# Kernel tuning notes

Measured on AMD Instinct MI355X. Metric: run time of the kernel, lower is better.

Reference implementation:

```python
import math
import jax, jax.numpy as jnp
from jax import lax
import numpy as np

D_MODEL = 2048
BATCH = 2
SEQ = 4096
DEPTH = 1

GRID_W = 64
CTX_LEN = 256
GLA_HEADS = 8
GLA_DK = 64
GLA_DV = 128
GLA_RANK = 16
GLA_TAU = 16.0
GLA_CHUNK = 64
DIFF_HEADS = 8
DIFF_DQK = 64
DIFF_DV = 128
D_FF = 5632
CONV_W = 3
Q_BLOCK = 128
ROPE_THETA = 10000.0
EPS = 1e-6

GLA_QK = GLA_HEADS * GLA_DK
GLA_V = GLA_HEADS * GLA_DV
DIFF_QK = DIFF_HEADS * 2 * DIFF_DQK
DIFF_V = DIFF_HEADS * DIFF_DV
IN_SIZES = [GLA_QK, GLA_QK, GLA_V, GLA_V, GLA_RANK, GLA_RANK, DIFF_QK, DIFF_QK, DIFF_V]
D_IN = sum(IN_SIZES)
IN_OFFSETS = [int(v) for v in np.cumsum(IN_SIZES)[:-1]]


def rms_norm(x, w):
    xf = x.astype(jnp.float32)
    y = xf * lax.rsqrt(jnp.mean(xf * xf, axis=-1, keepdims=True) + EPS)
    return (y * w.astype(jnp.float32)).astype(x.dtype)


def modulate(h, shift, scale):
    return h * (1.0 + scale) + shift


def to_heads(t, n, d):
    B, T, _ = t.shape
    return t.reshape(B, T, n, d).transpose(0, 2, 1, 3)


def from_heads(t):
    B, n, T, d = t.shape
    return t.transpose(0, 2, 1, 3).reshape(B, T, n * d)


def rope_axis(x, ang):
    half = x.shape[-1] // 2
    x1, x2 = x[..., :half], x[..., half:]
    cos = jnp.cos(ang).astype(x.dtype)
    sin = jnp.sin(ang).astype(x.dtype)
    return jnp.concatenate([x1 * cos - x2 * sin, x2 * cos + x1 * sin], axis=-1)


def rope_2d(x, ang_row, ang_col):
    r = x.shape[-1] // 2
    return jnp.concatenate([rope_axis(x[..., :r], ang_row), rope_axis(x[..., r:], ang_col)], axis=-1)


def gla_scan(q, k, v, log_a, s0):
    B, H, T, dk = q.shape
    dv = v.shape[-1]
    n = T // GLA_CHUNK

    def chunks(t):
        return jnp.moveaxis(t.astype(jnp.float32).reshape(B, H, n, GLA_CHUNK, t.shape[-1]), 2, 0)

    lower = jnp.tril(jnp.ones((GLA_CHUNK, GLA_CHUNK), dtype=bool))[:, :, None]

    def step(state, inp):
        qc, kc, vc, ac = inp
        b = jnp.cumsum(ac, axis=2)
        o_inter = jnp.einsum('bhid,bhde->bhie', qc * jnp.exp(b), state)
        rel = b[:, :, :, None, :] - b[:, :, None, :, :]
        decay = jnp.exp(jnp.where(lower, rel, -jnp.inf))
        scores = jnp.einsum('bhid,bhjd,bhijd->bhij', qc, kc, decay)
        o_intra = jnp.einsum('bhij,bhje->bhie', scores, vc)
        b_last = b[:, :, -1:, :]
        state = jnp.exp(b_last[:, :, 0, :])[..., None] * state + jnp.einsum(
            'bhjd,bhje->bhde', kc * jnp.exp(b_last - b), vc)
        return state, o_inter + o_intra

    s_final, o = lax.scan(step, s0.astype(jnp.float32), (chunks(q), chunks(k), chunks(v), chunks(log_a)))
    o = jnp.moveaxis(o, 0, 2).reshape(B, H, T, dv)
    return o.astype(v.dtype), s_final


def diff_softmax(q, k, v, lam):
    s = jnp.einsum('bhmqd,bhmkd->bhmqk', q, k).astype(jnp.float32) * (DIFF_DQK ** -0.5)
    p = jax.nn.softmax(s, axis=-1)
    a = p[:, :, 0] - lam * p[:, :, 1]
    return jnp.einsum('bhqk,bhkd->bhqd', a.astype(v.dtype), v)


def conv_ffn(h, w_up, conv_w, conv_b, w_down):
    u = h @ w_up
    T = u.shape[1]
    pad = CONV_W // 2
    up = jnp.pad(u, ((0, 0), (pad, pad), (0, 0)))
    u = sum(up[:, j:j + T] * conv_w[j] for j in range(CONV_W)) + conv_b
    gate, val = jnp.split(u, 2, axis=-1)
    return (jax.nn.silu(gate) * val) @ w_down


def hybrid_layer(x, ctx, c, c_ctx, w_ada, b_ada, norm1_w, w_in, w_a_up_f, b_a_f, w_a_up_b, b_a_b,
                 gla_onorm_w, diff_qnorm_w, diff_knorm_w, lambda_q1, lambda_k1, lambda_q2, lambda_k2,
                 diff_onorm_w, w_proj_gla, w_proj_diff, w_gate, b_gate, w_out, norm2_w, w_up, conv_w,
                 conv_b, w_down, ang_row, ang_col, lam_init, update_ctx):
    B, S, _ = x.shape
    sh1, sc1, g1, sh2, sc2, g2 = [m[:, None, :] for m in
                                  jnp.split(jax.nn.silu(c) @ w_ada + b_ada, 6, axis=-1)]
    sh1c, sc1c, g1c, sh2c, sc2c, g2c = jnp.split(jax.nn.silu(c_ctx) @ w_ada + b_ada, 6, axis=-1)

    h_l = modulate(rms_norm(x, norm1_w), sh1, sc1)
    h_c = modulate(rms_norm(ctx, norm1_w), sh1c, sc1c)
    gq_l, gk_l, gv_l, gr_l, gaf_l, gab_l, dq_l, dk_l, dv_l = jnp.split(h_l @ w_in, IN_OFFSETS, axis=-1)
    gq_c, gk_c, gv_c, gr_c, gaf_c, gab_c, dq_c, dk_c, dv_c = jnp.split(h_c @ w_in, IN_OFFSETS, axis=-1)

    def gla_heads(gq, gk, gv, gaf, gab):
        q = to_heads(gq, GLA_HEADS, GLA_DK) * (GLA_DK ** -0.5)
        k = to_heads(gk, GLA_HEADS, GLA_DK)
        v = to_heads(gv, GLA_HEADS, GLA_DV)
        la_f = to_heads(jax.nn.log_sigmoid((gaf @ w_a_up_f + b_a_f).astype(jnp.float32)) / GLA_TAU,
                        GLA_HEADS, GLA_DK)
        la_b = to_heads(jax.nn.log_sigmoid((gab @ w_a_up_b + b_a_b).astype(jnp.float32)) / GLA_TAU,
                        GLA_HEADS, GLA_DK)
        return q, k, v, la_f, la_b

    aq_l, ak_l, av_l, alf_l, alb_l = gla_heads(gq_l, gk_l, gv_l, gaf_l, gab_l)
    aq_c, ak_c, av_c, alf_c, alb_c = gla_heads(gq_c, gk_c, gv_c, gaf_c, gab_c)
    zeros = jnp.zeros((B, GLA_HEADS, GLA_DK, GLA_DV), jnp.float32)

    def flip(t):
        return jnp.flip(t, axis=2)

    o_cf, s_cf = gla_scan(aq_c, ak_c, av_c, alf_c, zeros)
    o_lf, _ = gla_scan(aq_l, ak_l, av_l, alf_l, s_cf)
    o_cb, s_cb = gla_scan(flip(aq_c), flip(ak_c), flip(av_c), flip(alb_c), zeros)
    o_lb, _ = gla_scan(flip(aq_l), flip(ak_l), flip(av_l), flip(alb_l), s_cb)

    def gla_out(o, r):
        return from_heads(rms_norm(o, gla_onorm_w)) * jax.nn.silu(r)

    def diff_qk(t, w):
        Bt, T, _ = t.shape
        t = t.reshape(Bt, T, DIFF_HEADS, 2, DIFF_DQK).transpose(0, 2, 3, 1, 4)
        return rms_norm(t, w)

    q_l = rope_2d(diff_qk(dq_l, diff_qnorm_w), ang_row, ang_col)
    k_l = rope_2d(diff_qk(dk_l, diff_knorm_w), ang_row, ang_col)
    k_c = diff_qk(dk_c, diff_knorm_w)
    v_l = to_heads(dv_l, DIFF_HEADS, DIFF_DV)
    v_c = to_heads(dv_c, DIFF_HEADS, DIFF_DV)
    lam = (jnp.exp(jnp.sum(lambda_q1.astype(jnp.float32) * lambda_k1.astype(jnp.float32)))
           - jnp.exp(jnp.sum(lambda_q2.astype(jnp.float32) * lambda_k2.astype(jnp.float32))) + lam_init)

    k_all = jnp.concatenate([k_c, k_l], axis=3)
    v_all = jnp.concatenate([v_c, v_l], axis=2)
    nb = S // Q_BLOCK
    q_blocks = jnp.moveaxis(q_l.reshape(B, DIFF_HEADS, 2, nb, Q_BLOCK, DIFF_DQK), 3, 0)
    o_diff = lax.map(lambda qb: diff_softmax(qb, k_all, v_all, lam), q_blocks)
    o_diff = jnp.moveaxis(o_diff, 0, 2).reshape(B, DIFF_HEADS, S, DIFF_DV)

    def diff_out(o):
        return from_heads(rms_norm(o, diff_onorm_w) * (1.0 - lam_init))

    def merge(h, ya, yb):
        g_a, g_b = jnp.split(jax.nn.sigmoid(h @ w_gate + b_gate), 2, axis=-1)
        return (g_a * (ya @ w_proj_gla) + g_b * (yb @ w_proj_diff)) @ w_out

    mix_l = merge(h_l, gla_out(o_lf + flip(o_lb), gr_l), diff_out(o_diff))
    x_new = x + g1 * mix_l
    h2_l = modulate(rms_norm(x_new, norm2_w), sh2, sc2)
    x_new = x_new + g2 * conv_ffn(h2_l, w_up, conv_w, conv_b, w_down)

    if update_ctx:
        q_c = diff_qk(dq_c, diff_qnorm_w)
        o_diff_c = diff_softmax(q_c, k_c, v_c, lam)
        mix_c = merge(h_c, gla_out(o_cf + flip(o_cb), gr_c), diff_out(o_diff_c))
        ctx = ctx + g1c * mix_c
        h2_c = modulate(rms_norm(ctx, norm2_w), sh2c, sc2c)
        ctx = ctx + g2c * conv_ffn(h2_c, w_up, conv_w, conv_b, w_down)
    return x_new, ctx


def setup_inputs(seed: int = 0) -> dict:
    key = jax.random.key(seed)
    ks = jax.random.split(key, 32)
    f32 = jnp.float32
    D = D_MODEL

    def nrm(k, shape, scale):
        return jax.random.normal(k, shape, f32) * scale

    def gain(k, shape):
        return 1.0 + 0.02 * jax.random.normal(k, shape, f32)

    return {
        "x": nrm(ks[0], (BATCH, SEQ, D), 1.0),
        "c": nrm(ks[1], (BATCH, D), 1.0),
        "ctx": nrm(ks[2], (BATCH, CTX_LEN, D), 1.0),
        "c_ctx": nrm(ks[3], (D,), 1.0),
        "w_ada": nrm(ks[4], (DEPTH, D, 6 * D), D ** -0.5),
        "b_ada": nrm(ks[5], (DEPTH, 6 * D), 0.01),
        "norm1_w": gain(ks[6], (DEPTH, D)),
        "w_in": nrm(ks[7], (DEPTH, D, D_IN), D ** -0.5),
        "w_a_up_f": nrm(ks[8], (DEPTH, GLA_RANK, GLA_QK), GLA_RANK ** -0.5),
        "b_a_f": 1.0 + nrm(ks[9], (DEPTH, GLA_QK), 0.1),
        "w_a_up_b": nrm(ks[10], (DEPTH, GLA_RANK, GLA_QK), GLA_RANK ** -0.5),
        "b_a_b": 1.0 + nrm(ks[11], (DEPTH, GLA_QK), 0.1),
        "gla_onorm_w": gain(ks[12], (DEPTH, GLA_DV)),
        "diff_qnorm_w": gain(ks[13], (DEPTH, DIFF_DQK)),
        "diff_knorm_w": gain(ks[14], (DEPTH, DIFF_DQK)),
        "lambda_q1": nrm(ks[15], (DEPTH, DIFF_DQK), 0.1),
        "lambda_k1": nrm(ks[16], (DEPTH, DIFF_DQK), 0.1),
        "lambda_q2": nrm(ks[17], (DEPTH, DIFF_DQK), 0.1),
        "lambda_k2": nrm(ks[18], (DEPTH, DIFF_DQK), 0.1),
        "diff_onorm_w": gain(ks[19], (DEPTH, DIFF_DV)),
        "w_proj_gla": nrm(ks[20], (DEPTH, GLA_V, D), GLA_V ** -0.5),
        "w_proj_diff": nrm(ks[21], (DEPTH, DIFF_V, D), DIFF_V ** -0.5),
        "w_gate": nrm(ks[22], (DEPTH, D, 2 * D), D ** -0.5),
        "b_gate": nrm(ks[23], (DEPTH, 2 * D), 0.01),
        "w_out": nrm(ks[24], (DEPTH, D, D), D ** -0.5),
        "norm2_w": gain(ks[25], (DEPTH, D)),
        "w_up": nrm(ks[26], (DEPTH, D, 2 * D_FF), D ** -0.5),
        "conv_w": nrm(ks[27], (DEPTH, CONV_W, 2 * D_FF), CONV_W ** -0.5),
        "conv_b": nrm(ks[28], (DEPTH, 2 * D_FF), 0.01),
        "w_down": nrm(ks[29], (DEPTH, D_FF, D), D_FF ** -0.5),
    }


def reference(x, c, ctx, c_ctx, w_ada, b_ada, norm1_w, w_in, w_a_up_f, b_a_f, w_a_up_b, b_a_b,
              gla_onorm_w, diff_qnorm_w, diff_knorm_w, lambda_q1, lambda_k1, lambda_q2, lambda_k2,
              diff_onorm_w, w_proj_gla, w_proj_diff, w_gate, b_gate, w_out, norm2_w, w_up, conv_w,
              conv_b, w_down):
    S = x.shape[1]
    ROWS = S // GRID_W
    pos_row = jnp.repeat(jnp.arange(ROWS), GRID_W).astype(jnp.float32)
    pos_col = jnp.tile(jnp.arange(GRID_W), ROWS).astype(jnp.float32)
    n_freq = DIFF_DQK // 4
    inv_freq = ROPE_THETA ** (-jnp.arange(n_freq, dtype=jnp.float32) / n_freq)
    ang_row = pos_row[:, None] * inv_freq
    ang_col = pos_col[:, None] * inv_freq
    for i in range(DEPTH):
        lam_init = 0.8 - 0.6 * math.exp(-0.3 * i)
        x, ctx = hybrid_layer(
            x, ctx, c, c_ctx, w_ada[i], b_ada[i], norm1_w[i], w_in[i], w_a_up_f[i], b_a_f[i],
            w_a_up_b[i], b_a_b[i], gla_onorm_w[i], diff_qnorm_w[i], diff_knorm_w[i], lambda_q1[i],
# ... rest of the reference not shown
```

## Files before the change

kernel.hip:

```cpp
#include <hip/hip_runtime.h>
#include <hip/hip_cooperative_groups.h>
#include <cstdio>
#include <cstdint>
namespace cg = cooperative_groups;
namespace pg8 {
#define PG8_LAS __attribute__((address_space(3)))
typedef unsigned short bf16_t;
typedef short bf16x8 __attribute__((ext_vector_type(8)));
typedef float f32x4 __attribute__((ext_vector_type(4)));
typedef unsigned u32x4 __attribute__((ext_vector_type(4)));
constexpr int BM = 256, BK = 64, HALF = 128, HTB = HALF * BK * 2  , STAGE_BYTES = 8 * HTB, NXCD = 8, WGM = 8;

__host__ __device__ __forceinline__ int lds_byte(int r, int c) { const int st = (r >> 4) * 2 + (c >> 5), rr = r & 15, cc = c & 31, ob = rr * 64 + cc * 2; return st * 1024 + (ob ^ (((ob >> 9) & 1) << 5)); }
__host__ __device__ __forceinline__ void stage_rc(int b, int& R, int& C) { const int st = b / 1024, sb = b % 1024, swz = sb ^ (((sb >> 9) & 1) << 5); R = (st >> 1) * 16 + swz / 64; C = (st & 1) * 32 + (swz % 64) / 2; }
__host__ __device__ __forceinline__ int perm32(int rho) { const int n = rho >> 4, i = rho & 15; return 8 * (i >> 2) + 4 * n + (i & 3); }

struct Unit { int pm, pn; };
struct Gemm { const bf16_t* A; const bf16_t* Bt; int M, N, K; };

struct StaticOrder {
    int nM, nN, nwg, G, c, conv;
    __host__ __device__ void init(int M, int N, int G_, int c_) { nM = M / BM; nN = N / BM; nwg = nM * nN; G = G_; c = c_; conv = 0; }
    __host__ __device__ long arow(int pm) const { return conv ? (long)(pm / 17) * 4096 + 254 * (pm % 17) - 1 : (long)pm * BM; }
    __host__ __device__ bool next(int i, Unit& u) const {
// ... 90 lines not shown
            PG8_STAGE(PG8_SB(0, 1), b2 + hstep, voffB);
            PG8_WAIT_V(6); PG8_BAR; PG8_MMA(1, 1, At, B1); PG8_BAR;
            PG8_LDB(B0, 1, 0); PG8_SCHED; PG8_LDA(At, 1, 0); PG8_STAGE(PG8_SA(0, 1), a2 + hstep, voffA);
            PG8_WAIT_L(8); PG8_BAR; PG8_WAIT_L(0); PG8_MMA(0, 0, At, B0); PG8_BAR; PG8_SCHED;
            PG8_LDB(B1, 1, 1); PG8_STAGE(PG8_SB(1, 0), b3, voffB);
            PG8_BAR; PG8_WAIT_L(0); PG8_MMA(0, 1, At, B1); PG8_BAR;
            PG8_LDA(At, 1, 1); PG8_STAGE(PG8_SA(1, 0), a3, voffA);
            PG8_BAR; PG8_WAIT_L(0); PG8_MMA(1, 0, At, B0); PG8_BAR; PG8_SCHED;
            PG8_STAGE(PG8_SB(1, 1), b3 + hstep, voffB);
            PG8_WAIT_V(6); PG8_BAR; PG8_MMA(1, 1, At, B1); PG8_BAR;
            }
        }
        if constexpr (ALIGN_EPI) { if (wr == 0) PG8_BAR; }
        if constexpr (!Epi::AFTER_DRAIN) { E(acc, cur, wr, wc, fr, fq); S.done(cur); }
        if (!has_next) break;
#pragma unroll
        for (int a = 0; a < 2; ++a)
#pragma unroll
            for (int b = 0; b < 2; ++b)
#pragma unroll
                for (int m = 0; m < 4; ++m)
#pragma unroll
                    for (int n = 0; n < 2; ++n) acc[a][b][m][n] = (f32x4){0.f, 0.f, 0.f, 0.f};
        cur = nxt; cA = nA; cB = nB; ++ui;
        if constexpr (ALIGN_EPI) { if (wr == 1) PG8_BAR; }
    }
    PG8_WAIT_V(0);
    if constexpr (!ALIGN_EPI) { if (wr == 0) PG8_BAR; }
    PG8_BAR;
    if constexpr (Epi::AFTER_DRAIN) { E.fused(acc, cur, wr, wc, fr, fq, lds, wid, lane); S.done(cur); }
#undef PG8_SA
#undef PG8_SB
#undef PG8_STAGE
#undef PG8_LDA
#undef PG8_LDB
#undef PG8_MMA
#undef PG8_WAIT_V
#undef PG8_WAIT_L
#undef PG8_BAR
#undef PG8_SCHED
}
}

#define GAS __attribute__((address_space(1)))
#define LAS __attribute__((address_space(3)))
typedef unsigned short bf16;
typedef unsigned v4u __attribute__((ext_vector_type(4)));
typedef unsigned v2u __attribute__((ext_vector_type(2)));
typedef float f32x4 __attribute__((ext_vector_type(4)));
typedef float f32x16 __attribute__((ext_vector_type(16)));
typedef short bf16x8 __attribute__((ext_vector_type(8)));
typedef short s16x4 __attribute__((ext_vector_type(4)));
typedef short v4i16_t __attribute__((ext_vector_type(4)));
#define LDS_WAIT() asm volatile("s_waitcnt lgkmcnt(0)" ::: "memory")
#define MFMA16(a, b, c) __builtin_amdgcn_mfma_f32_16x16x32_bf16((a), (b), (c), 0, 0, 0)
#define MFMA32(a, b, c) __builtin_amdgcn_mfma_f32_32x32x16_bf16((a), (b), (c), 0, 0, 0)

typedef float f32x2_t __attribute__((ext_vector_type(2))); typedef __bf16 bf16x2_t __attribute__((ext_vector_type(2)));
__device__ __forceinline__ unsigned pk2(float lo, float hi) { f32x2_t v = {lo, hi}; bf16x2_t b = __builtin_convertvector(v, bf16x2_t); return __builtin_bit_cast(unsigned, b); }
__device__ __forceinline__ unsigned f2bf(float f) { return pk2(f, f) & 0xffffu; }
__device__ __forceinline__ float bf2f(unsigned short h) { return __builtin_bit_cast(float, (unsigned)h << 16); }
__device__ __forceinline__ float bflo(unsigned u) { return __builtin_bit_cast(float, u << 16); }
__device__ __forceinline__ float bfhi(unsigned u) { return __builtin_bit_cast(float, u & 0xffff0000u); }
__device__ __forceinline__ float wave_sum(float v) {
#pragma unroll
    for (int o = 1; o < 64; o <<= 1) v += __shfl_xor(v, o);
    return v;
}
__device__ __forceinline__ float sigmoidf_(float x) { return __builtin_amdgcn_rcpf(1.f + __expf(-x)); }
__device__ __forceinline__ float siluf_(float x) { return x * __builtin_amdgcn_rcpf(1.f + __expf(-x)); }
__device__ __forceinline__ float logsigf_(float z) { return fminf(z, 0.f) - __logf(1.f + __expf(-fabsf(z))); }
__device__ __forceinline__ int crow(int r, int hi) { return (r & 3) + 8 * (r >> 2) + 4 * hi; }

constexpr int DM = 2048, NB = 2, SEQ = 4096, CTXL = 256;
constexpr int ML = NB * SEQ, MC = NB * CTXL, MT = ML + MC;
constexpr int NCAT = 10496, NACT = 6144, DFF = 5632, NUP = 11264, DIN = 6176;
constexpr int NITEM1 = 2 * 8 * 2 * 68;
constexpr float EPS = 1e-6f;
constexpr float LAM_INIT = 0.2f;
constexpr int NW = 8, NT = 512;
constexpr int LDS_BYTES = 147456;

constexpr size_t MiB = 1u << 20;
constexpr size_t WS_LAM = 4096, WS_BAR = 8192, WS_MOD = 65536;
constexpr size_t WS_WPG = 277 * MiB, WS_WPD = 281 * MiB, WS_WO = 395 * MiB, WS_WDN = 1 * MiB;
constexpr size_t WS_H = 23 * MiB, WS_WCAT = 57 * MiB, WS_LR = 98 * MiB, WS_GDEC = 100 * MiB;
constexpr size_t WS_U = 23 * MiB, WS_T1 = 23 * MiB, WS_H2 = 23 * MiB, WS_WUP = 351 * MiB, WS_ACT2 = 111 * MiB;
constexpr size_t WS_ACT1 = 111 * MiB, WS_G = 213 * MiB, WS_U2 = 111 * MiB;
constexpr size_t WS_S = 287 * MiB, WS_MRG = 287 * MiB, WS_YA = 319 * MiB, WS_YB = 335 * MiB, WS_END = 403 * MiB;

struct Args { const float* in[30]; float* out; unsigned char* ws; int ph_lo, ph_hi; };

namespace epi {
using pg8::Unit; using pg8::f32x4; using pg8::u32x4; using pg8::cvt_pk_bf16; using pg8::BM; using pg8::HALF;
#define EPI_LOOP for (int ai = 0; ai < 2; ++ai) for (int m = 0; m < 4; ++m) for (int bj = 0; bj < 2; ++bj)

struct EpiP2 {
    static constexpr bool PERM = true, AFTER_DRAIN = false; static constexpr int MIDK = 0;
    bf16* ACT1; bf16* G; float* LR; const float* b_gate;
    __device__ __forceinline__ void operator()(const f32x4 (&acc)[2][2][4][2], const Unit& u, int wr, int wc, int fr, int fq) const {
        const int row0 = u.pm * BM + wr * 64 + fr, cin = wc * 32 + 8 * fq;
        if (u.pn < 24) {
            const float sc = (u.pn < 2) ? 0.125f : 1.0f;
#pragma unroll
            EPI_LOOP { const f32x4 v0 = acc[ai][bj][m][0] * sc, v1 = acc[ai][bj][m][1] * sc;
                u32x4 w; w.x = cvt_pk_bf16(v0[0], v0[1]); w.y = cvt_pk_bf16(v0[2], v0[3]); w.z = cvt_pk_bf16(v1[0], v1[1]); w.w = cvt_pk_bf16(v1[2], v1[3]);
                *(u32x4*)(ACT1 + (size_t)(row0 + ai * HALF + m * 16) * NACT + u.pn * BM + bj * HALF + cin) = w; }
        } else if (u.pn < 40) {
            if (u.pm < ML / BM) {
                const int ch = (u.pn - 24) * 128 + cin;
                const f32x4 ba0 = *(const f32x4*)(b_gate + ch), ba1 = *(const f32x4*)(b_gate + ch + 4), bb0 = *(const f32x4*)(b_gate + 2048 + ch), bb1 = *(const f32x4*)(b_gate + 2048 + ch + 4);
#pragma unroll
                for (int ai = 0; ai < 2; ++ai)
#pragma unroll
                    for (int m = 0; m < 4; ++m) {
                        const f32x4 za0 = acc[ai][0][m][0] + ba0, za1 = acc[ai][0][m][1] + ba1, zb0 = acc[ai][1][m][0] + bb0, zb1 = acc[ai][1][m][1] + bb1;
                        float rr[8], gg[8];
#pragma unroll
                        for (int e = 0; e < 8; ++e) { const float za = e < 4 ? za0[e & 3] : za1[e & 3], zb = e < 4 ? zb0[e & 3] : zb1[e & 3];
                            const float da = 1.f + __expf(-za), db = 1.f + __expf(-zb); gg[e] = __builtin_amdgcn_rcpf(db); rr[e] = db * __builtin_amdgcn_rcpf(da); }
                        u32x4 wr_, wg_; wr_.x = cvt_pk_bf16(rr[0], rr[1]); wr_.y = cvt_pk_bf16(rr[2], rr[3]); wr_.z = cvt_pk_bf16(rr[4], rr[5]); wr_.w = cvt_pk_bf16(rr[6], rr[7]);
                        wg_.x = cvt_pk_bf16(gg[0], gg[1]); wg_.y = cvt_pk_bf16(gg[2], gg[3]); wg_.z = cvt_pk_bf16(gg[4], gg[5]); wg_.w = cvt_pk_bf16(gg[6], gg[7]);
                        bf16* gp = G + (size_t)(row0 + ai * HALF + m * 16) * 4096 + ch; *(u32x4*)gp = wr_; *(u32x4*)(gp + 2048) = wg_; }
            }
        } else {
            if (wc == 0) {
#pragma unroll
                for (int ai = 0; ai < 2; ++ai)
#pragma unroll
                    for (int m = 0; m < 4; ++m) { float* p = LR + (size_t)(row0 + ai * HALF + m * 16) * 32 + 8 * fq;
                        *(f32x4*)p = acc[ai][0][m][0]; *(f32x4*)(p + 4) = acc[ai][0][m][1]; }
            }
        }
    }
};
struct EpiMrg2 {
    static constexpr bool PERM = true, AFTER_DRAIN = false; static constexpr int MIDK = 16;
    const bf16* G; bf16* MRG;
    __device__ __forceinline__ void mid(f32x4 (&acc)[2][2][4][2], const Unit& u, int wr, int wc, int fr, int fq) const {
        int row0 = u.pm * BM + wr * 64 + fr, c0 = u.pn * BM + wc * 32 + 8 * fq;
        asm volatile("" : "+v"(row0), "+v"(c0));
#pragma unroll
        EPI_LOOP { const int row = row0 + ai * HALF + m * 16, col = c0 + bj * HALF;
            const u32x4 gr = *(const u32x4*)(G + (size_t)row * 4096 + col);
            f32x4 v0 = acc[ai][bj][m][0], v1 = acc[ai][bj][m][1];
            v0[0] *= bflo(gr.x); v0[1] *= bfhi(gr.x); v0[2] *= bflo(gr.y); v0[3] *= bfhi(gr.y);
            v1[0] *= bflo(gr.z); v1[1] *= bfhi(gr.z); v1[2] *= bflo(gr.w); v1[3] *= bfhi(gr.w);
            acc[ai][bj][m][0] = v0; acc[ai][bj][m][1] = v1; __builtin_amdgcn_sched_barrier(0); }
    }
    __device__ __forceinline__ void operator()(const f32x4 (&acc)[2][2][4][2], const Unit& u, int wr, int wc, int fr, int fq) const {
        const int row0 = u.pm * BM + wr * 64 + fr, c0 = u.pn * BM + wc * 32 + 8 * fq;
#pragma unroll
        EPI_LOOP { const int row = row0 + ai * HALF + m * 16, col = c0 + bj * HALF;
            const u32x4 g = *(const u32x4*)(G + (size_t)row * 4096 + 2048 + col);
            const f32x4 a0 = acc[ai][bj][m][0], a1 = acc[ai][bj][m][1];
            u32x4 w; w.x = cvt_pk_bf16(a0[0] * bflo(g.x), a0[1] * bfhi(g.x)); w.y = cvt_pk_bf16(a0[2] * bflo(g.y), a0[3] * bfhi(g.y));
            w.z = cvt_pk_bf16(a1[0] * bflo(g.z), a1[1] * bfhi(g.z)); w.w = cvt_pk_bf16(a1[2] * bflo(g.w), a1[3] * bfhi(g.w));
            *(u32x4*)(MRG + (size_t)row * DM + col) = w; }
    }
};
struct EpiRes {
    static constexpr bool PERM = true, AFTER_DRAIN = false; static constexpr int MIDK = 0;
    const float* base; float* out; const float* gate;
    __device__ __forceinline__ void operator()(const f32x4 (&acc)[2][2][4][2], const Unit& u, int wr, int wc, int fr, int fq) const {
        const int row0 = u.pm * BM + wr * 64 + fr, c0 = u.pn * BM + wc * 32 + 8 * fq;
        const float* gb = gate + (size_t)((u.pm * BM) / SEQ) * 12288;
#pragma unroll
        EPI_LOOP { const int row = row0 + ai * HALF + m * 16, col = c0 + bj * HALF;
            const f32x4 g0 = *(const f32x4*)(gb + col), g1 = *(const f32x4*)(gb + col + 4);
            const float* bp = base + (size_t)row * DM + col; const f32x4 x0 = *(const f32x4*)bp, x1 = *(const f32x4*)(bp + 4);
            float* p = out + (size_t)row * DM + col; *(f32x4*)p = x0 + g0 * acc[ai][bj][m][0]; *(f32x4*)(p + 4) = x1 + g1 * acc[ai][bj][m][1]; }
    }
};
struct EpiPlain {
    static constexpr bool PERM = true, AFTER_DRAIN = false; static constexpr int MIDK = 0;
    bf16* O; int ldc;
    __device__ __forceinline__ void operator()(const f32x4 (&acc)[2][2][4][2], const Unit& u, int wr, int wc, int fr, int fq) const {
        const int row0 = u.pm * BM + wr * 64 + fr, c0 = u.pn * BM + wc * 32 + 8 * fq;
#pragma unroll
        EPI_LOOP { const f32x4 v0 = acc[ai][bj][m][0], v1 = acc[ai][bj][m][1];
            u32x4 w; w.x = cvt_pk_bf16(v0[0], v0[1]); w.y = cvt_pk_bf16(v0[2], v0[3]); w.z = cvt_pk_bf16(v1[0], v1[1]); w.w = cvt_pk_bf16(v1[2], v1[3]);
            *(u32x4*)(O + (size_t)(row0 + ai * HALF + m * 16) * ldc + c0 + bj * HALF) = w; }
    }
};
struct EpiConv {
    static constexpr bool PERM = true, AFTER_DRAIN = false; static constexpr int MIDK = 0;
    bf16* ACT2; const float* conv_w; const float* conv_b; __attribute__((address_space(3))) unsigned* halo;
    __device__ __forceinline__ void operator()(const f32x4 (&acc)[2][2][4][2], const Unit& u, int wr, int wc, int fr, int fq) const {
        unsigned P[2][4][8];
#pragma unroll
        for (int ai = 0; ai < 2; ++ai)
#pragma unroll
            for (int m = 0; m < 4; ++m)
#pragma unroll
                for (int bj = 0; bj < 2; ++bj) { const f32x4 v0 = acc[ai][bj][m][0], v1 = acc[ai][bj][m][1];
                    P[ai][m][4 * bj + 0] = cvt_pk_bf16(v0[0], v0[1]); P[ai][m][4 * bj + 1] = cvt_pk_bf16(v0[2], v0[3]);
                    P[ai][m][4 * bj + 2] = cvt_pk_bf16(v1[0], v1[1]); P[ai][m][4 * bj + 3] = cvt_pk_bf16(v1[2], v1[3]); }
#pragma unroll
        for (int ai = 0; ai < 2; ++ai) { const int rb = 2 * ai + wr;
            if (fr == 0) { __attribute__((address_space(3))) unsigned* hp = halo + (((rb * 2 + 0) * 4 + wc) * 4 + fq) * 8;
#pragma unroll
                for (int e = 0; e < 8; ++e) hp[e] = P[ai][0][e]; }
            if (fr == 15) { __attribute__((address_space(3))) unsigned* hp = halo + (((rb * 2 + 1) * 4 + wc) * 4 + fq) * 8;
#pragma unroll
                for (int e = 0; e < 8; ++e) hp[e] = P[ai][3][e]; } }
        asm volatile("s_waitcnt lgkmcnt(0)" ::: "memory");
        __builtin_amdgcn_s_barrier();
        asm volatile("" ::: "memory");
        const int c8 = u.pn * 128 + wc * 32 + 8 * fq;
        float wg[3][8], wv[3][8], bg[8], bv[8];
#pragma unroll
        for (int j = 0; j < 3; ++j) { const float* cw = conv_w + (size_t)j * NUP + c8;
            const f32x4 a0 = *(const f32x4*)cw, a1 = *(const f32x4*)(cw + 4), b0 = *(const f32x4*)(cw + DFF), b1 = *(const f32x4*)(cw + DFF + 4);
            wg[j][0] = a0[0]; wg[j][1] = a0[1]; wg[j][2] = a0[2]; wg[j][3] = a0[3]; wg[j][4] = a1[0]; wg[j][5] = a1[1]; wg[j][6] = a1[2]; wg[j][7] = a1[3];
            wv[j][0] = b0[0]; wv[j][1] = b0[1]; wv[j][2] = b0[2]; wv[j][3] = b0[3]; wv[j][4] = b1[0]; wv[j][5] = b1[1]; wv[j][6] = b1[2]; wv[j][7] = b1[3]; }
        { const f32x4 a0 = *(const f32x4*)(conv_b + c8), a1 = *(const f32x4*)(conv_b + c8 + 4), b0 = *(const f32x4*)(conv_b + DFF + c8), b1 = *(const f32x4*)(conv_b + DFF + c8 + 4);
          bg[0] = a0[0]; bg[1] = a0[1]; bg[2] = a0[2]; bg[3] = a0[3]; bg[4] = a1[0]; bg[5] = a1[1]; bg[6] = a1[2]; bg[7] = a1[3];
          bv[0] = b0[0]; bv[1] = b0[1]; bv[2] = b0[2]; bv[3] = b0[3]; bv[4] = b1[0]; bv[5] = b1[1]; bv[6] = b1[2]; bv[7] = b1[3]; }
        const int kt = u.pm % 17, bb = u.pm / 17;
#pragma unroll
        for (int ai = 0; ai < 2; ++ai) { const int rb = 2 * ai + wr;
#pragma unroll
            for (int m = 0; m < 4; ++m) {
                const int i = 128 * ai + 64 * wr + 16 * m + fr, t = 254 * kt + i - 1;
                unsigned up[8], dn[8];
#pragma unroll
                for (int e = 0; e < 8; ++e) {
                    const unsigned su = (fr == 15) ? P[ai][m > 0 ? m - 1 : 0][e] : P[ai][m][e];
                    const unsigned sd = (fr == 0) ? P[ai][m < 3 ? m + 1 : 3][e] : P[ai][m][e];
                    up[e] = (unsigned)__builtin_amdgcn_update_dpp(0, (int)su, 0x121, 0xf, 0xf, false);
// ... 108 lines not shown
        __builtin_amdgcn_s_waitcnt(0);
        unsigned nloc = b.st[0], nx = b.st[1];
        if (nloc == 0u) { xcd_barrier_complete(bar, b.x, nloc, nx); b.st[0] = nloc; b.st[1] = nx; }
        const unsigned old = xb_add(&bar[XB_XSUB(b.x)], 1u);
        const unsigned gen = old / nloc;
        if (old + 1u == (gen + 1u) * nloc) {
            __builtin_amdgcn_fence(__ATOMIC_RELEASE, "agent");
            asm volatile("s_waitcnt vmcnt(0)" ::: "memory");
            const unsigned og = xb_add(&bar[XB_TOP], 1u);
            const unsigned tg = og / nx;
            if (og + 1u == (tg + 1u) * nx) xb_add(&bar[XB_TOPGEN], 1u);
            else XB_SPIN(xb_ld(&bar[XB_TOPGEN]) == tg, bar);
            __builtin_amdgcn_fence(__ATOMIC_ACQUIRE, "agent");
            xb_add(&bar[XB_XGEN(b.x)], 1u);
            asm volatile("s_waitcnt vmcnt(0)" ::: "memory");
        } else {
            XB_SPIN(xb_ld(&bar[XB_XGEN(b.x)]) == gen, bar);
            __builtin_amdgcn_fence(__ATOMIC_ACQUIRE, "agent");
            asm volatile("s_waitcnt vmcnt(0)" ::: "memory");
        }
    }
    __syncthreads();
}

__global__ void __launch_bounds__(NT, 2) mega_fwd(Args args) {
    extern __shared__ __attribute__((aligned(16))) unsigned char lds_raw[];
    LAS unsigned char* lds = (LAS unsigned char*)lds_raw;
    cg::grid_group grid = cg::this_grid();
    const int tid = threadIdx.x, lane = tid & 63, wave = __builtin_amdgcn_readfirstlane(tid >> 6);
    const int G_ = gridDim.x, bid = blockIdx.x;
    const int gw = bid * NW + wave, NGW = G_ * NW;
    const int lo = args.ph_lo, hi = args.ph_hi;
    const bool multi = (hi - lo) > 1;
    unsigned char* ws = args.ws;
    volatile LAS unsigned* xst = (volatile LAS unsigned*)(lds + LDS_BYTES - 16);
    if (tid < 4) xst[tid] = 0u;
    __syncthreads();
    XcdBarrier xb; xb.bar = (unsigned*)(ws + WS_BAR); xb.x = 0; xb.st = xst;
    if (multi && bid == 0) { unsigned* bw = (unsigned*)(ws + WS_BAR); for (int i = tid; i < XCD_BAR_WORDS; i += NT) bw[i] = 0u; }
#ifndef MK_RPT
#define MK_RPT 0
#endif
#define RPT(k) ((MK_RPT >> (k)) & 1)
#define IN(k) (lo <= (k) && (k) < hi)
#define SEAM(k) do { if (multi && IN((k) + 1)) { if ((k) == 0) { grid.sync(); xb = xcd_barrier_post((unsigned*)(ws + WS_BAR), xst); } else xcd_barrier(xb); } } while (0)

    const float* x = args.in[0]; const float* cvec = args.in[1]; const float* ctx = args.in[2]; const float* c_ctx = args.in[3];
    const float* w_ada = args.in[4]; const float* b_ada = args.in[5]; const float* norm1_w = args.in[6]; const float* w_in = args.in[7];
    const float* w_a_up_f = args.in[8]; const float* b_a_f = args.in[9]; const float* w_a_up_b = args.in[10]; const float* b_a_b = args.in[11];
    const float* gla_onorm_w = args.in[12]; const float* qnorm_w = args.in[13]; const float* knorm_w = args.in[14];
    const float* diff_onorm_w = args.in[19]; const float* w_proj_gla = args.in[20]; const float* w_proj_diff = args.in[21];
    const float* w_gate = args.in[22]; const float* b_gate = args.in[23]; const float* w_out = args.in[24]; const float* norm2_w = args.in[25];
    const float* w_up = args.in[26]; const float* conv_w = args.in[27]; const float* conv_b = args.in[28]; const float* w_down = args.in[29];
    float* out = args.out;
    float* MOD = (float*)(ws + WS_MOD); float* LAMP = (float*)(ws + WS_LAM);
    bf16* WCAT = (bf16*)(ws + WS_WCAT); bf16* WPG = (bf16*)(ws + WS_WPG); bf16* WPD = (bf16*)(ws + WS_WPD); bf16* WO = (bf16*)(ws + WS_WO);
    bf16* WUP = (bf16*)(ws + WS_WUP); bf16* WDN = (bf16*)(ws + WS_WDN);
    bf16* H = (bf16*)(ws + WS_H); bf16* H2 = (bf16*)(ws + WS_H2); bf16* ACT1 = (bf16*)(ws + WS_ACT1); bf16* GB = (bf16*)(ws + WS_G);
    float* LR = (float*)(ws + WS_LR); float* GDEC = (float*)(ws + WS_GDEC); float* UB = (float*)(ws + WS_U); bf16* SB = (bf16*)(ws + WS_S);
    bf16* YA = (bf16*)(ws + WS_YA); bf16* YB = (bf16*)(ws + WS_YB); float* T1 = (float*)(ws + WS_T1); bf16* MRG = (bf16*)(ws + WS_MRG);
    bf16* U2 = (bf16*)(ws + WS_U2); bf16* ACT2 = (bf16*)(ws + WS_ACT2);

    if (IN(0)) { for (int rep_ = 0; rep_ <= RPT(0); ++rep_) {
        {
            LAS float* sc = (LAS float*)lds; LAS float* red = sc + 3 * DM;
            for (int i = tid; i < 3 * DM; i += NT) { const int v = i / DM, k = i % DM; const float s = v < 2 ? cvec[v * DM + k] : c_ctx[k]; sc[i] = siluf_(s); }
            __syncthreads();
            const int cl = tid % 12, rl = tid / 12;
            for (int cb = bid; cb < 256; cb += G_) {
                f32x4 a0 = {0.f, 0.f, 0.f, 0.f}, a1 = a0, a2 = a0;
                if (tid < 504) {
                    const float* wp = w_ada + 48 * cb + 4 * cl;
                    for (int k = rl; k < DM; k += 42) { const f32x4 w = *(const f32x4*)(wp + (size_t)k * 12288); a0 += w * sc[k]; a1 += w * sc[DM + k]; a2 += w * sc[2 * DM + k]; }
                    LAS float* rp = red + (rl * 12 + cl) * 12;
#pragma unroll
                    for (int e = 0; e < 4; ++e) { rp[e] = a0[e]; rp[4 + e] = a1[e]; rp[8 + e] = a2[e]; }
                }
                __syncthreads();
                if (tid < 144) { const int cl2 = tid / 12, ve = tid % 12, v = ve >> 2, e = ve & 3; float s = 0.f;
                    for (int r2 = 0; r2 < 42; ++r2) s += red[(r2 * 12 + cl2) * 12 + ve];
                    const int n = 48 * cb + 4 * cl2 + e; MOD[v * 12288 + n] = s + b_ada[n]; }
                __syncthreads();
            }
            if (bid == 0 && tid == 0) { float s1 = 0.f, s2 = 0.f;
                for (int i = 0; i < 64; ++i) { s1 += args.in[15][i] * args.in[16][i]; s2 += args.in[17][i] * args.in[18][i]; }
                LAMP[0] = expf(s1) - expf(s2) + LAM_INIT; }
        }
        {
            LAS float* scr = (LAS float*)(lds + wave * 16384);
            constexpr int NITEMS = 2 * 32 * 96 + 32 * 128 + 32 * 1 + 2 * 16 * 64 + 32 * 64;
            for (int it = gw; it < NITEMS; it += NGW) {
                int r = it;
                TRJOB(w_in, DIN, 2048, 0, WCAT, 0, 3072)
                TRJOB(w_in, DIN, 2048, 3104, WCAT, 3072, 3072)
                { const int ni_ = 32 * 128;
                  if (r < ni_) { const int kb_ = r / 128, nb_ = r % 128, row0_ = 32 * nb_, T_ = row0_ >> 8, rr_ = row0_ & 255;
                      const int col0_ = rr_ < 128 ? 128 * T_ + rr_ : 2048 + 128 * T_ + (rr_ - 128);
                      tr_item(w_gate, 4096, 64 * kb_, col0_, WCAT, 2048, 6144 + row0_, scr, lane); continue; } r -= ni_; }
                TRJOB(w_in, DIN, 2048, 3072, WCAT, 10240, 32)
                TRJOB2(w_proj_gla, 2048, 1024, 0, WPG, 2048, 0, 0, 2048)
                TRJOB2(w_proj_diff, 2048, 1024, 0, WPG, 2048, 1024, 0, 2048)
                TRJOB(w_out, 2048, 2048, 0, WO, 0, 2048)
            }
            v4u* z = (v4u*)(WCAT + (size_t)10272 * 2048);
            for (int i = bid * NT + tid; i < 224 * 2048 / 8; i += G_ * NT) z[i] = (v4u){0u, 0u, 0u, 0u};
        }
        __syncthreads(); }
        SEAM(0);
    }

    if (IN(1)) { for (int rep_ = 0; rep_ <= RPT(1); ++rep_) {
        for (int r = gw; r < MT; r += 2 * NGW) {
            const int r2 = r + NGW; const bool hb = r2 < MT; const int rb = hb ? r2 : r;
            const float* sa = r < ML ? x + (size_t)r * DM : ctx + (size_t)(r - ML) * DM;
            const float* sb = rb < ML ? x + (size_t)rb * DM : ctx + (size_t)(rb - ML) * DM;
            norm_mod_row2(sa, sb, hb, norm1_w, MOD + (size_t)(r < ML ? r / SEQ : 2) * 12288, MOD + (size_t)(rb < ML ? rb / SEQ : 2) * 12288, 0, H + (size_t)r * DM, H + (size_t)rb * DM, lane);
        }
        __syncthreads(); }
        SEAM(1);
    }

    if (IN(2)) { for (int rep_ = 0; rep_ <= RPT(2); ++rep_) {
        pg8::Gemm g{H, WCAT, MT, NCAT, DM}; pg8::StaticOrder S; S.init(MT, NCAT, G_, bid);
        epi::EpiP2 E{ACT1, GB, LR, b_gate};
        pg8::gemm_phase<epi::EpiP2, pg8::StaticOrder, true, true>(lds, g, S, E);
        {
            const int nun = (MT / 256) * (NCAT / 256), rounds = (nun + G_ - 1) / G_, nlast = nun - (rounds - 1) * G_;
            int nidle = G_ - nlast, j = bid - nlast;
            if (nidle == 0) { nidle = G_; j = bid; }
            if (j >= 0) {
                LAS float* scr = (LAS float*)(lds + wave * 16384);
                for (int it = j * NW + wave; it < 32 * 352 + 88 * 64; it += nidle * NW) {
                    if (it < 32 * 352) { const int kb = it / 352, nb = it % 352, row0 = 32 * nb, T = row0 >> 8, rr = row0 & 255;
                        const int col0 = rr < 128 ? 128 * T + rr : DFF + 128 * T + (rr - 128);
                        tr_item(w_up, NUP, 64 * kb, col0, WUP, 2048, row0, scr, lane); }
                    else { const int r = it - 32 * 352, kb = r / 64, nb = r % 64; tr_item(w_down, 2048, 64 * kb, 32 * nb, WDN, DFF, 32 * nb, scr, lane); } }
            }
        }
        __syncthreads(); }
        SEAM(2);
    }

    if (IN(3)) { for (int rep_ = 0; rep_ <= RPT(3); ++rep_) {
        {
            LAS float* tab = (LAS float*)(lds + 131072);
            for (int i = tid; i < 1024; i += NT) { const int pos_ = i >> 4, f = i & 15;
                const float invf = exp2f(-(float)f * (13.287712379549449f / 16.f));
                float sn, cs; sincosf((float)pos_ * invf, &sn, &cs); tab[2 * i] = cs; tab[2 * i + 1] = sn; }
            __syncthreads();
            const int l8 = lane & 7;
            const bool lower = ((l8 >> 1) & 1) == 0;
            for (int wi0 = gw; wi0 < MT * 4; wi0 += 2 * NGW) {
                v4u raw[2]; bool ok[2]; bf16* ptr[2];
#pragma unroll
                for (int u = 0; u < 2; ++u) { const int wi = wi0 + u * NGW, r = wi >> 2, gi = 8 * (wi & 3) + (lane >> 3);
                    ok[u] = (wi < MT * 4) && !(r >= ML && gi < 16);
                    ptr[u] = ACT1 + (size_t)(ok[u] ? r : 0) * NACT + 3072 + 64 * gi + 8 * l8;
                    raw[u] = ok[u] ? *(const v4u*)ptr[u] : (v4u){0u, 0u, 0u, 0u}; }
#pragma unroll
                for (int u = 0; u < 2; ++u) {
                    if (!ok[u]) continue;
                    const int wi = wi0 + u * NGW, r = wi >> 2, gi = 8 * (wi & 3) + (lane >> 3);
                    const bool isq = gi < 16;
                    float y[8] = {bflo(raw[u].x), bfhi(raw[u].x), bflo(raw[u].y), bfhi(raw[u].y), bflo(raw[u].z), bfhi(raw[u].z), bflo(raw[u].w), bfhi(raw[u].w)};
                    float ss = 0.f;
#pragma unroll
                    for (int e = 0; e < 8; ++e) ss += y[e] * y[e];
                    ss += __shfl_xor(ss, 1); ss += __shfl_xor(ss, 2); ss += __shfl_xor(ss, 4);
                    const float rs = rsqrtf(ss * (1.f / 64.f) + EPS);
                    const float* nwp = (isq ? qnorm_w : knorm_w) + 8 * l8;
#pragma unroll
                    for (int e = 0; e < 8; ++e) y[e] = y[e] * rs * nwp[e];
                    if (r < ML) {
                        const int t = r & (SEQ - 1); const int pos_ = (l8 < 4) ? (t >> 6) : (t & 63);
                        const float qs = isq ? 0.125f * 1.4426950408889634f : 1.0f;
                        const LAS float* tp = tab + 2 * (pos_ * 16 + 8 * (l8 & 1));
#pragma unroll
                        for (int e = 0; e < 8; ++e) {
                            const float yp = __shfl_xor(y[e], 2);
                            const float cs = tp[2 * e], sn = tp[2 * e + 1];
                            y[e] = (lower ? (y[e] * cs - yp * sn) : (y[e] * cs + yp * sn)) * qs;
                        }
                    }
                    v4u o; o.x = pk2(y[0], y[1]); o.y = pk2(y[2], y[3]); o.z = pk2(y[4], y[5]); o.w = pk2(y[6], y[7]);
                    *(v4u*)ptr[u] = o;
                }
            }
            __syncthreads();
        }
        {
            LAS unsigned char* wl = lds + wave * 18176;
            LAS float* tot = (LAS float*)(wl + 17920);
            const int l31 = lane & 31, hh = lane >> 5, qq = (lane & 15) >> 2, pp = lane & 3, blk = (lane >> 4) & 1;
            for (int item = gw; item < NITEM1; item += NGW) {
                const int c = item % 68, chain = item / 68, dir = chain & 1, bh = chain >> 1, h = bh & 7, b = bh >> 3;
                const int R0 = (c < 4) ? ML + 256 * b + (dir ? 192 - 64 * c : 64 * c) : SEQ * b + (dir ? SEQ - 64 * (c - 3) : 64 * (c - 4));
                const float* wup = (dir ? w_a_up_b : w_a_up_f) + 64 * h + lane;
                const float bias = (dir ? b_a_b : b_a_f)[64 * h + lane];
                int lri[16];
#pragma unroll
                for (int q4 = 0; q4 < 4; ++q4) { const f32x4 t_ = *(const f32x4*)(LR + (size_t)(R0 + lane) * 32 + 16 * dir + 4 * q4);
                    lri[4 * q4] = __float_as_int(t_.x); lri[4 * q4 + 1] = __float_as_int(t_.y); lri[4 * q4 + 2] = __float_as_int(t_.z); lri[4 * q4 + 3] = __float_as_int(t_.w); }
                float wu[16];
#pragma unroll
                for (int r2 = 0; r2 < 16; ++r2) wu[r2] = wup[r2 * 512];
                { const bf16* kp = ACT1 + (size_t)(R0 + lane) * NACT + 512 + 64 * h;
#pragma unroll
                  for (int c8 = 0; c8 < 8; ++c8) *(LAS v4u*)(wl + lane * 144 + 16 * c8) = *(const v4u*)(kp + 8 * c8); }
                LDS_WAIT(); asm volatile("" ::: "memory");
                float bsum = 0.f;
                for (int p = 0; p < 64; ++p) {
                    const int rho = dir ? 63 - p : p;
                    float z = bias;
#pragma unroll
                    for (int r2 = 0; r2 < 16; ++r2) z += __int_as_float(__builtin_amdgcn_readlane(lri[r2], rho)) * wu[r2];
                    bsum += logsigf_(z) * (1.f / 16.f);
                    LAS bf16* kq = (LAS bf16*)(wl + rho * 144) + lane;
                    *kq = (bf16)f2bf(bf2f(*kq) * __expf(-bsum));
                }
                const float et = __expf(bsum);
                tot[lane] = et; GDEC[(size_t)item * 64 + lane] = et;
#pragma unroll 1
                for (int eh = 0; eh < 2; ++eh) {
                    { const bf16* vp = ACT1 + (size_t)R0 * NACT + 1024 + 128 * h + 64 * eh;
#pragma unroll
                      for (int k2 = 0; k2 < 8; ++k2) { const int idx = lane + 64 * k2, row = idx >> 3, c8 = idx & 7;
                        const v4u t = *(const v4u*)(vp + (size_t)row * NACT + 8 * c8);
                        LAS unsigned char* dp = wl + 9216 + row * 136 + 16 * c8; *(LAS v2u*)dp = (v2u){t.x, t.y}; *(LAS v2u*)(dp + 8) = (v2u){t.z, t.w}; } }
                    LDS_WAIT(); asm volatile("" ::: "memory");
#pragma unroll
                    for (int db = 0; db < 2; ++db)
#pragma unroll
                        for (int eb = 0; eb < 2; ++eb) {
                            f32x16 acc;
#pragma unroll
                            for (int i = 0; i < 16; ++i) acc[i] = 0.f;
#pragma unroll
                            for (int s = 0; s < 4; ++s) {
                                const LAS unsigned char* ap = wl + (16 * s + 4 * hh + qq) * 144 + 64 * db + 32 * blk + 8 * pp;
                                const LAS unsigned char* bp = wl + 9216 + (16 * s + 4 * hh + qq) * 136 + 64 * eb + 32 * blk + 8 * pp;
                                const s16x4 alo = __builtin_bit_cast(s16x4, __builtin_amdgcn_ds_read_tr16_b64_v4i16((LAS v4i16_t*)ap));
                                const s16x4 ahi = __builtin_bit_cast(s16x4, __builtin_amdgcn_ds_read_tr16_b64_v4i16((LAS v4i16_t*)(ap + 8 * 144)));
                                const s16x4 blo = __builtin_bit_cast(s16x4, __builtin_amdgcn_ds_read_tr16_b64_v4i16((LAS v4i16_t*)bp));
                                const s16x4 bhi = __builtin_bit_cast(s16x4, __builtin_amdgcn_ds_read_tr16_b64_v4i16((LAS v4i16_t*)(bp + 8 * 136)));
                                acc = MFMA32(__builtin_shufflevector(alo, ahi, 0, 1, 2, 3, 4, 5, 6, 7), __builtin_shufflevector(blo, bhi, 0, 1, 2, 3, 4, 5, 6, 7), acc);
                            }
                            float* up = UB + (size_t)item * 8192 + (size_t)(64 * eh + 32 * eb + l31) * 64 + 32 * db + 4 * hh;
#pragma unroll
                            for (int g4 = 0; g4 < 4; ++g4) { const f32x4 t = *(const LAS f32x4*)(tot + 32 * db + 8 * g4 + 4 * hh);
                                *(f32x4*)(up + 8 * g4) = (f32x4){acc[4 * g4] * t.x, acc[4 * g4 + 1] * t.y, acc[4 * g4 + 2] * t.z, acc[4 * g4 + 3] * t.w}; }
                        }
                    LDS_WAIT(); asm volatile("" ::: "memory");
                }
            }
        }
        __syncthreads(); }
        SEAM(3);
    }

    if (IN(4)) { for (int rep_ = 0; rep_ <= RPT(4); ++rep_) {
        {
            typedef float f32x2_ __attribute__((ext_vector_type(2)));
            for (int ti = bid * NT + tid; ti < 131072; ti += G_ * NT) {
                const int chain = ti >> 12, el = ti & 4095, e = el >> 5, d2 = (el & 31) * 2;
                f32x2_ sv = {0.f, 0.f};
                const float* up = UB + (size_t)chain * 68 * 8192 + e * 64 + d2; const float* gp = GDEC + (size_t)chain * 68 * 64 + d2;
                bf16* sp = SB + (size_t)chain * 64 * 8192 + e * 64 + d2;
#pragma unroll 1
                for (int c0 = 0; c0 < 68; c0 += 17) {
                    f32x2_ uu[17], gg[17];
#pragma unroll
// ... 310 lines not shown
```

Before: 1.518 ms.

## Simplify gate epilogue, precompute rope table globally, offload QK-norm from heavy waves

The gate GEMM epilogue now writes plain per-channel sigmoids instead of a paired ratio and gate, and the merge epilogue recomputes the ratio with a reciprocal. The w_gate transpose becomes a plain contiguous job. The rotary sin/cos table is built once into workspace in an earlier phase instead of in LDS per block, which removes a block barrier. The QK-norm/rope loop is restricted to waves that do not carry an extra GLA chunk item, so that work sits on the otherwise idle waves. The cost is extra global reads of the table and the second gate half in the merge epilogue.

```diff
diff --git a/kernel.hip b/kernel.hip
--- a/kernel.hip
+++ b/kernel.hip
@@ -196,7 +196,7 @@
 constexpr int LDS_BYTES = 147456;
 
 constexpr size_t MiB = 1u << 20;
-constexpr size_t WS_LAM = 4096, WS_BAR = 8192, WS_MOD = 65536;
+constexpr size_t WS_LAM = 4096, WS_BAR = 8192, WS_TAB = 32768  , WS_MOD = 65536;
 constexpr size_t WS_WPG = 277 * MiB, WS_WPD = 281 * MiB, WS_WO = 395 * MiB, WS_WDN = 1 * MiB;
 constexpr size_t WS_H = 23 * MiB, WS_WCAT = 57 * MiB, WS_LR = 98 * MiB, WS_GDEC = 100 * MiB;
 constexpr size_t WS_U = 23 * MiB, WS_T1 = 23 * MiB, WS_H2 = 23 * MiB, WS_WUP = 351 * MiB, WS_ACT2 = 111 * MiB;
@@ -222,20 +222,13 @@
                 *(u32x4*)(ACT1 + (size_t)(row0 + ai * HALF + m * 16) * NACT + u.pn * BM + bj * HALF + cin) = w; }
         } else if (u.pn < 40) {
             if (u.pm < ML / BM) {
-                const int ch = (u.pn - 24) * 128 + cin;
-                const f32x4 ba0 = *(const f32x4*)(b_gate + ch), ba1 = *(const f32x4*)(b_gate + ch + 4), bb0 = *(const f32x4*)(b_gate + 2048 + ch), bb1 = *(const f32x4*)(b_gate + 2048 + ch + 4);
-#pragma unroll
-                for (int ai = 0; ai < 2; ++ai)
-#pragma unroll
-                    for (int m = 0; m < 4; ++m) {
-                        const f32x4 za0 = acc[ai][0][m][0] + ba0, za1 = acc[ai][0][m][1] + ba1, zb0 = acc[ai][1][m][0] + bb0, zb1 = acc[ai][1][m][1] + bb1;
-                        float rr[8], gg[8];
-#pragma unroll
-                        for (int e = 0; e < 8; ++e) { const float za = e < 4 ? za0[e & 3] : za1[e & 3], zb = e < 4 ? zb0[e & 3] : zb1[e & 3];
-                            const float da = 1.f + __expf(-za), db = 1.f + __expf(-zb); gg[e] = __builtin_amdgcn_rcpf(db); rr[e] = db * __builtin_amdgcn_rcpf(da); }
-                        u32x4 wr_, wg_; wr_.x = cvt_pk_bf16(rr[0], rr[1]); wr_.y = cvt_pk_bf16(rr[2], rr[3]); wr_.z = cvt_pk_bf16(rr[4], rr[5]); wr_.w = cvt_pk_bf16(rr[6], rr[7]);
-                        wg_.x = cvt_pk_bf16(gg[0], gg[1]); wg_.y = cvt_pk_bf16(gg[2], gg[3]); wg_.z = cvt_pk_bf16(gg[4], gg[5]); wg_.w = cvt_pk_bf16(gg[6], gg[7]);
-                        bf16* gp = G + (size_t)(row0 + ai * HALF + m * 16) * 4096 + ch; *(u32x4*)gp = wr_; *(u32x4*)(gp + 2048) = wg_; }
+                const int c0 = (u.pn - 24) * BM + cin;
+#pragma unroll
+                EPI_LOOP { const int col = c0 + bj * HALF; const f32x4 b0 = *(const f32x4*)(b_gate + col), b1 = *(const f32x4*)(b_gate + col + 4);
+                    const f32x4 v0 = acc[ai][bj][m][0] + b0, v1 = acc[ai][bj][m][1] + b1;
+                    u32x4 w; w.x = cvt_pk_bf16(sigmoidf_(v0[0]), sigmoidf_(v0[1])); w.y = cvt_pk_bf16(sigmoidf_(v0[2]), sigmoidf_(v0[3]));
+                    w.z = cvt_pk_bf16(sigmoidf_(v1[0]), sigmoidf_(v1[1])); w.w = cvt_pk_bf16(sigmoidf_(v1[2]), sigmoidf_(v1[3]));
+                    *(u32x4*)(G + (size_t)(row0 + ai * HALF + m * 16) * 4096 + col) = w; }
             }
         } else {
             if (wc == 0) {
@@ -256,10 +249,12 @@
         asm volatile("" : "+v"(row0), "+v"(c0));
 #pragma unroll
         EPI_LOOP { const int row = row0 + ai * HALF + m * 16, col = c0 + bj * HALF;
-            const u32x4 gr = *(const u32x4*)(G + (size_t)row * 4096 + col);
+            const bf16* gp = G + (size_t)row * 4096 + col; const u32x4 ga = *(const u32x4*)gp, gb = *(const u32x4*)(gp + 2048);
             f32x4 v0 = acc[ai][bj][m][0], v1 = acc[ai][bj][m][1];
-            v0[0] *= bflo(gr.x); v0[1] *= bfhi(gr.x); v0[2] *= bflo(gr.y); v0[3] *= bfhi(gr.y);
-            v1[0] *= bflo(gr.z); v1[1] *= bfhi(gr.z); v1[2] *= bflo(gr.w); v1[3] *= bfhi(gr.w);
+#define RC_(x) __builtin_amdgcn_rcpf(x)
+            v0[0] *= bflo(ga.x) * RC_(bflo(gb.x)); v0[1] *= bfhi(ga.x) * RC_(bfhi(gb.x)); v0[2] *= bflo(ga.y) * RC_(bflo(gb.y)); v0[3] *= bfhi(ga.y) * RC_(bfhi(gb.y));
+            v1[0] *= bflo(ga.z) * RC_(bflo(gb.z)); v1[1] *= bfhi(ga.z) * RC_(bfhi(gb.z)); v1[2] *= bflo(ga.w) * RC_(bflo(gb.w)); v1[3] *= bfhi(ga.w) * RC_(bfhi(gb.w));
+#undef RC_
             acc[ai][bj][m][0] = v0; acc[ai][bj][m][1] = v1; __builtin_amdgcn_sched_barrier(0); }
     }
     __device__ __forceinline__ void operator()(const f32x4 (&acc)[2][2][4][2], const Unit& u, int wr, int wc, int fr, int fq) const {
@@ -534,6 +529,10 @@
                     const int n = 48 * cb + 4 * cl2 + e; MOD[v * 12288 + n] = s + b_ada[n]; }
                 __syncthreads();
             }
+            if (bid == 1 % G_) { float* tabg = (float*)(ws + WS_TAB);
+                for (int i = tid; i < 1024; i += NT) { const int pos_ = i >> 4, f = i & 15;
+                    const float invf = exp2f(-(float)f * (13.287712379549449f / 16.f));
+                    float sn, cs; sincosf((float)pos_ * invf, &sn, &cs); tabg[2 * i] = cs; tabg[2 * i + 1] = sn; } }
             if (bid == 0 && tid == 0) { float s1 = 0.f, s2 = 0.f;
                 for (int i = 0; i < 64; ++i) { s1 += args.in[15][i] * args.in[16][i]; s2 += args.in[17][i] * args.in[18][i]; }
                 LAMP[0] = expf(s1) - expf(s2) + LAM_INIT; }
@@ -545,10 +544,7 @@
                 int r = it;
                 TRJOB(w_in, DIN, 2048, 0, WCAT, 0, 3072)
                 TRJOB(w_in, DIN, 2048, 3104, WCAT, 3072, 3072)
-                { const int ni_ = 32 * 128;
-                  if (r < ni_) { const int kb_ = r / 128, nb_ = r % 128, row0_ = 32 * nb_, T_ = row0_ >> 8, rr_ = row0_ & 255;
-                      const int col0_ = rr_ < 128 ? 128 * T_ + rr_ : 2048 + 128 * T_ + (rr_ - 128);
-                      tr_item(w_gate, 4096, 64 * kb_, col0_, WCAT, 2048, 6144 + row0_, scr, lane); continue; } r -= ni_; }
+                TRJOB(w_gate, 4096, 2048, 0, WCAT, 6144, 4096)
                 TRJOB(w_in, DIN, 2048, 3072, WCAT, 10240, 32)
                 TRJOB2(w_proj_gla, 2048, 1024, 0, WPG, 2048, 0, 0, 2048)
                 TRJOB2(w_proj_diff, 2048, 1024, 0, WPG, 2048, 1024, 0, 2048)
@@ -595,24 +591,22 @@
 
     if (IN(3)) { for (int rep_ = 0; rep_ <= RPT(3); ++rep_) {
         {
-            LAS float* tab = (LAS float*)(lds + 131072);
-            for (int i = tid; i < 1024; i += NT) { const int pos_ = i >> 4, f = i & 15;
-                const float invf = exp2f(-(float)f * (13.287712379549449f / 16.f));
-                float sn, cs; sincosf((float)pos_ * invf, &sn, &cs); tab[2 * i] = cs; tab[2 * i + 1] = sn; }
-            __syncthreads();
+            const float* tab = (const float*)(ws + WS_TAB);
+            const int nheavy = (NITEM1 > NGW && NITEM1 - NGW < NGW) ? NITEM1 - NGW : 0;
+            const int rw = gw - nheavy, nrw = NGW - nheavy;
             const int l8 = lane & 7;
             const bool lower = ((l8 >> 1) & 1) == 0;
-            for (int wi0 = gw; wi0 < MT * 4; wi0 += 2 * NGW) {
+            if (rw >= 0) for (int wi0 = rw; wi0 < MT * 4; wi0 += 2 * nrw) {
                 v4u raw[2]; bool ok[2]; bf16* ptr[2];
 #pragma unroll
-                for (int u = 0; u < 2; ++u) { const int wi = wi0 + u * NGW, r = wi >> 2, gi = 8 * (wi & 3) + (lane >> 3);
+                for (int u = 0; u < 2; ++u) { const int wi = wi0 + u * nrw, r = wi >> 2, gi = 8 * (wi & 3) + (lane >> 3);
                     ok[u] = (wi < MT * 4) && !(r >= ML && gi < 16);
                     ptr[u] = ACT1 + (size_t)(ok[u] ? r : 0) * NACT + 3072 + 64 * gi + 8 * l8;
                     raw[u] = ok[u] ? *(const v4u*)ptr[u] : (v4u){0u, 0u, 0u, 0u}; }
 #pragma unroll
                 for (int u = 0; u < 2; ++u) {
                     if (!ok[u]) continue;
-                    const int wi = wi0 + u * NGW, r = wi >> 2, gi = 8 * (wi & 3) + (lane >> 3);
+                    const int wi = wi0 + u * nrw, r = wi >> 2, gi = 8 * (wi & 3) + (lane >> 3);
                     const bool isq = gi < 16;
                     float y[8] = {bflo(raw[u].x), bfhi(raw[u].x), bflo(raw[u].y), bfhi(raw[u].y), bflo(raw[u].z), bfhi(raw[u].z), bflo(raw[u].w), bfhi(raw[u].w)};
                     float ss = 0.f;
@@ -626,7 +620,7 @@
                     if (r < ML) {
                         const int t = r & (SEQ - 1); const int pos_ = (l8 < 4) ? (t >> 6) : (t & 63);
                         const float qs = isq ? 0.125f * 1.4426950408889634f : 1.0f;
-                        const LAS float* tp = tab + 2 * (pos_ * 16 + 8 * (l8 & 1));
+                        const float* tp = tab + 2 * (pos_ * 16 + 8 * (l8 & 1));
 #pragma unroll
                         for (int e = 0; e < 8; ++e) {
                             const float yp = __shfl_xor(y[e], 2);
@@ -638,7 +632,6 @@
                     *(v4u*)ptr[u] = o;
                 }
             }
-            __syncthreads();
         }
         {
             LAS unsigned char* wl = lds + wave * 18176;
```

Measured after the change: 1.509 ms. About the same (-0.6%).
